# Kernel tuning notes

Measured on AMD Instinct MI355X. Metric: run time of the kernel, lower is better.

Reference implementation:

```python
import math, functools
import jax, jax.numpy as jnp
from jax import lax

D_MODEL = 1024
BATCH = 8
SEQ = 2048
DEPTH = 4
DEC_BATCH = 128
DEC_SEQ = 8
PAST_LEN = 16384

F32 = jnp.float32
N_MIXERS = 4
N_META = 16
CHUNK = 128
EXPAND = 2
D_INNER = EXPAND * D_MODEL
NORM_EPS = 1e-6
L_LRU = (DEPTH + 3) // 4
L_S5 = (DEPTH + 2) // 4
L_RWKV = (DEPTH + 1) // 4
L_RET = DEPTH // 4
LRU_CONV_W = 4
LRU_BLOCKS = 16
LRU_BLOCK = D_INNER // LRU_BLOCKS
LRU_C = 8.0
S5_GROUP = 16
S5_GROUPS = D_INNER // S5_GROUP
S5_STATE = 64
RWKV_HEAD = 64
RWKV_HEADS = D_INNER // RWKV_HEAD
RWKV_DECAY_LORA = 64
RWKV_A_LORA = 64
RWKV_LN_EPS = 64e-5
RET_HEADS = 4
RET_DK = D_MODEL // RET_HEADS
RET_DV = D_INNER // RET_HEADS
ROPE_BASE = 10000.0


def rms_norm(x, g):
    xf = x.astype(F32)
    y = xf * lax.rsqrt(jnp.mean(xf * xf, axis=-1, keepdims=True) + NORM_EPS)
    return (y * g.astype(F32)).astype(x.dtype)


def rope(x, pos):
    half = x.shape[-1] // 2
    inv = ROPE_BASE ** (-jnp.arange(half, dtype=F32) / half)
    ang = pos.astype(F32)[:, None] * inv[None, :]
    cos = jnp.cos(ang)[None, :, None, :]
    sin = jnp.sin(ang)[None, :, None, :]
    x1, x2 = x[..., :half], x[..., half:]
    return jnp.concatenate([x1 * cos - x2 * sin, x2 * cos + x1 * sin], axis=-1)


def _lin_comb(l, r):
    return (l[0] * r[0], r[0] * l[1] + r[1])


def _cmul(ar, ai, br, bi):
    return (ar * br - ai * bi, ar * bi + ai * br)


def _clin_comb(l, r):
    a_r, a_i = _cmul(l[0], l[1], r[0], r[1])
    t_r, t_i = _cmul(r[0], r[1], l[2], l[3])
    return (a_r, a_i, t_r + r[2], t_i + r[3])


def lru_chunk(p, carry, xn, pos0):
    conv_buf, h0 = carry
    b, l, _ = xn.shape
    uz = xn @ p['w_in']
    u, gate = uz[..., :D_INNER], uz[..., D_INNER:]
    ext = jnp.concatenate([conv_buf.astype(u.dtype), u], axis=1)
    cw = p['conv_w']
    xc = p['conv_b'] + sum(ext[:, j:j + l] * cw[j] for j in range(LRU_CONV_W))
    xb = xc.reshape(b, l, LRU_BLOCKS, LRU_BLOCK)
    gate_r = jax.nn.sigmoid((jnp.einsum('blhi,hij->blhj', xb, p['wa']) + p['ba']).astype(F32)).reshape(b, l, D_INNER)
    gate_i = jax.nn.sigmoid((jnp.einsum('blhi,hij->blhj', xb, p['wx']) + p['bx']).astype(F32)).reshape(b, l, D_INNER)
    log_a = -LRU_C * gate_r * jax.nn.softplus(-p['lam'].astype(F32))
    a = jnp.exp(log_a)
    bx = jnp.sqrt(-jnp.expm1(2.0 * log_a)) * gate_i * xc.astype(F32)
    bx = bx.at[:, 0].add(a[:, 0] * h0.astype(F32))
    _, h = lax.associative_scan(_lin_comb, (a, bx), axis=1)
    y = h.astype(xn.dtype) * jax.nn.silu(gate)
    return (ext[:, l:].astype(conv_buf.dtype), h[:, -1].astype(h0.dtype)), y @ p['w_out']


def s5_chunk(p, carry, xn, pos0):
    s_re, s_im = carry
    b, l, _ = xn.shape
    uz = xn @ p['w_in']
    u, gate = uz[..., :D_INNER], uz[..., D_INNER:]
    uf = u.astype(F32)
    dt = jnp.exp(p['log_dt'].astype(F32))[:, None]
    a_re, a_im = p['a_re'].astype(F32), p['a_im'].astype(F32)
    mag = jnp.exp(dt * a_re)
    ang = dt * a_im
    ab_re, ab_im = mag * jnp.cos(ang), mag * jnp.sin(ang)
    den = a_re * a_re + a_im * a_im
    f_re = ((ab_re - 1.0) * a_re + ab_im * a_im) / den
    f_im = (ab_im * a_re - (ab_re - 1.0) * a_im) / den
    b_re, b_im = p['b_re'].astype(F32), p['b_im'].astype(F32)
    bb_re = f_re[..., None] * b_re - f_im[..., None] * b_im
    bb_im = f_re[..., None] * b_im + f_im[..., None] * b_re
    ug = uf.reshape(b, l, S5_GROUPS, S5_GROUP)
    bu_re = jnp.einsum('blgc,gnc->blgn', ug, bb_re)
    bu_im = jnp.einsum('blgc,gnc->blgn', ug, bb_im)
    sr, si = s_re.astype(F32), s_im.astype(F32)
    bu_re = bu_re.at[:, 0].add(ab_re * sr - ab_im * si)
    bu_im = bu_im.at[:, 0].add(ab_re * si + ab_im * sr)
    shp = bu_re.shape
    _, _, x_re, x_im = lax.associative_scan(
        _clin_comb, (jnp.broadcast_to(ab_re, shp), jnp.broadcast_to(ab_im, shp), bu_re, bu_im), axis=1)
    c_re, c_im = p['c_re'].astype(F32), p['c_im'].astype(F32)
    y = jnp.einsum('blgn,gcn->blgc', x_re, c_re) - jnp.einsum('blgn,gcn->blgc', x_im, c_im)
    y = y.reshape(b, l, D_INNER) + p['d'].astype(F32) * uf
    y = jax.nn.gelu(y).astype(xn.dtype)
    y = y * jax.nn.sigmoid(y @ p['glu_w'] + p['glu_b'])
    y = y * jax.nn.silu(gate)
    return (x_re[:, -1].astype(s_re.dtype), x_im[:, -1].astype(s_im.dtype)), y @ p['w_out']


def rwkv_chunk(p, carry, xn, pos0):
    x_prev, s0 = carry
    b, l, _ = xn.shape
    shifted = jnp.concatenate([x_prev[:, None].astype(xn.dtype), xn[:, :-1]], axis=1)
    xx = shifted - xn
    mu = p['mu']
    xr, xw, xk, xv, xa, xg = (xn + xx * mu[n] for n in range(6))
    r = xr @ p['w_r']
    k = xk @ p['w_k']
    v = xv @ p['w_v']
    g = jax.nn.silu(xg @ p['w_g'])
    w_raw = (p['w0'] + jnp.tanh(xw @ p['w1']) @ p['w2']).astype(F32)
    decay = jnp.exp(-jnp.exp(-jax.nn.softplus(-w_raw) - 0.5))
    a = jax.nn.sigmoid((p['a0'] + (xa @ p['a1']) @ p['a2']).astype(F32))
    hd = lambda t: t.astype(F32).reshape(b, l, RWKV_HEADS, RWKV_HEAD)
    per_head = lambda t: t.astype(F32).reshape(RWKV_HEADS, RWKV_HEAD)
    r, k, v, a, decay = hd(r), hd(k), hd(v), hd(a), hd(decay)
    kk = k * per_head(p['k_k'])
    kk = kk * lax.rsqrt(jnp.maximum(jnp.sum(kk * kk, axis=-1, keepdims=True), 1e-24))
    k = k * (1.0 + (a - 1.0) * per_head(p['k_a']))
    tm = lambda t: jnp.swapaxes(t, 0, 1)

    def step(s, inp):
        r_t, w_t, k_t, v_t, a_t, b_t = inp
        sa = jnp.einsum('bhvk,bhk->bhv', s, a_t)
        s = s * w_t[:, :, None, :] + sa[..., None] * b_t[:, :, None, :] + v_t[..., None] * k_t[:, :, None, :]
        return s, jnp.einsum('bhvk,bhk->bhv', s, r_t)

    s_new, y = lax.scan(step, s0.astype(F32), (tm(r), tm(decay), tm(k), tm(v), tm(-kk), tm(kk * a)))
    y = tm(y)
    mean = jnp.mean(y, axis=-1, keepdims=True)
    var = jnp.mean(jnp.square(y - mean), axis=-1, keepdims=True)
    yn = (y - mean) * lax.rsqrt(var + RWKV_LN_EPS) * per_head(p['ln_w']) + per_head(p['ln_b'])
    bonus = jnp.sum(r * k * per_head(p['r_k']), axis=-1, keepdims=True) * v
    out = (yn + bonus).reshape(b, l, D_INNER).astype(xn.dtype) * g
    return (xn[:, -1].astype(x_prev.dtype), s_new.astype(s0.dtype)), out @ p['w_o']


def ret_chunk(p, carry, xn, pos0):
    (s0,) = carry
    b, l, _ = xn.shape
    pos = pos0 + jnp.arange(l, dtype=jnp.int32)
    q = rope((xn @ p['w_q']).astype(F32).reshape(b, l, RET_HEADS, RET_DK), pos)
    k = rope((xn @ p['w_k']).astype(F32).reshape(b, l, RET_HEADS, RET_DK), pos) * (RET_DK ** -0.5)
    v = (xn @ p['w_v']).astype(F32).reshape(b, l, RET_HEADS, RET_DV)
    g = jax.nn.silu(xn @ p['w_g'])
    log_g = jnp.log1p(-jnp.exp2(-5.0 - jnp.arange(RET_HEADS, dtype=F32)))
    n = jnp.arange(l, dtype=F32)
    diff = n[:, None] - n[None, :]
    mask = jnp.where(diff[None] >= 0, jnp.exp(diff[None] * log_g[:, None, None]), 0.0)
    scores = jnp.einsum('blhd,bmhd->bhlm', q, k) * mask
    s0f = s0.astype(F32)
    y = jnp.einsum('bhlm,bmhe->blhe', scores, v)
    y = y + jnp.einsum('blhd,bhde->blhe', q, s0f) * jnp.exp((n[:, None] + 1.0) * log_g)[None, :, :, None]
    kw = k * jnp.exp((l - 1.0 - n)[:, None] * log_g)[None, :, :, None]
    s_new = jnp.exp(l * log_g)[None, :, None, None] * s0f + jnp.einsum('bmhd,bmhe->bhde', kw, v)
    y = y * lax.rsqrt(jnp.mean(y * y, axis=-1, keepdims=True) + NORM_EPS)
    out = y.reshape(b, l, D_INNER).astype(xn.dtype) * g
    return (s_new.astype(s0.dtype),), out @ p['w_o']


def run_prompt(chunk_fn, carry, xn):
    b, t, d = xn.shape
    carry, y_meta = chunk_fn(carry, xn[:, :N_META], 0)
    n_chunks = (t - N_META) // CHUNK
    xc = jnp.swapaxes(xn[:, N_META:].reshape(b, n_chunks, CHUNK, d), 0, 1)
    starts = N_META + CHUNK * jnp.arange(n_chunks, dtype=jnp.int32)

    def body(c, inp):
        start, xk = inp
        return chunk_fn(c, xk, start)

    carry, yc = lax.scan(body, carry, (starts, xc))
    y = jnp.swapaxes(yc, 0, 1).reshape(b, n_chunks * CHUNK, yc.shape[-1])
    return carry, jnp.concatenate([y_meta.astype(y.dtype), y], axis=1)


def prompt_init_carry(m, b):
    z = lambda *s: jnp.zeros(s, F32)
    if m == 0:
        return (z(b, LRU_CONV_W - 1, D_INNER), z(b, D_INNER))
    if m == 1:
        return (z(b, S5_GROUPS, S5_STATE), z(b, S5_GROUPS, S5_STATE))
    if m == 2:
        return (z(b, D_MODEL), z(b, RWKV_HEADS, RWKV_HEAD, RWKV_HEAD))
    return (z(b, RET_HEADS, RET_DK, RET_DV),)


def setup_inputs(seed: int = 0) -> dict:
    key = jax.random.key(seed)
    keys = iter(jax.random.split(key, 96))

    def nrm(shape, scale):
        return scale * jax.random.normal(next(keys), shape, F32)

    def uni(shape, lo, hi):
        return jax.random.uniform(next(keys), shape, F32, lo, hi)

    D, E = D_MODEL, D_INNER
    sd, se = D ** -0.5, E ** -0.5
    u_lam = uni((L_LRU, E), 0.9, 0.999)
    s_lam = u_lam ** (1.0 / LRU_C)
    w0_base = jnp.tile(jnp.linspace(-6.0, -1.0, RWKV_HEAD, dtype=F32), RWKV_HEADS)
    return {
        'x_prompt': nrm((BATCH, SEQ, D), 1.0),
        'x_sample': nrm((DEC_BATCH, DEC_SEQ, D), 1.0),
# ... rest of the reference not shown
```

## Files before the change

### kernel.hip

```cpp
#include <hip/hip_runtime.h>
#include <hip/hip_cooperative_groups.h>
#include <cstdio>
namespace cg = cooperative_groups;

typedef unsigned short bf16_t;
typedef short bf16x8 __attribute__((ext_vector_type(8)));
typedef float f32x4 __attribute__((ext_vector_type(4)));

constexpr int D = 1024, E = 2048, NB = 8, SEQT = 2064, NSB = 128, DSEQ = 8;
constexpr int RP = NB * SEQT;
constexpr int R = RP + NSB * DSEQ;
constexpr int MT = R / 128;
constexpr int RPAD = 17664;
constexpr int NTHREADS = 512;
constexpr int LDS_BYTES = 147456;
constexpr float EPS = 1e-6f;

constexpr size_t O_YP = 0;
constexpr size_t O_YS = O_YP + (size_t)NB * 2048 * D;
constexpr size_t O_P_LRU_CONV = O_YS + (size_t)NSB * DSEQ * D;
constexpr size_t O_P_LRU_H = O_P_LRU_CONV + (size_t)NB * 3 * E;
constexpr size_t O_P_S5_RE = O_P_LRU_H + (size_t)NB * E;
constexpr size_t O_P_S5_IM = O_P_S5_RE + (size_t)NB * 128 * 64;
constexpr size_t O_P_RW_SHIFT = O_P_S5_IM + (size_t)NB * 128 * 64;
// ... 8 lines not shown
constexpr size_t O_S_RET = O_S_RW_WKV + (size_t)NSB * 32 * 64 * 64;

enum { I_XP = 0, I_XS, I_ST_LRU_CONV, I_ST_LRU_H, I_ST_S5_RE, I_ST_S5_IM, I_ST_RW_SHIFT, I_ST_RW_WKV, I_ST_RET, I_META,
       I_NPRE, I_NPOST, I_LRU_WIN, I_LRU_CW, I_LRU_CB, I_LRU_WA, I_LRU_BA, I_LRU_WX, I_LRU_BX, I_LRU_LAM, I_LRU_WOUT,
       I_S5_WIN, I_S5_LOGDT, I_S5_ARE, I_S5_AIM, I_S5_BRE, I_S5_BIM, I_S5_CRE, I_S5_CIM, I_S5_D, I_S5_GLUW, I_S5_GLUB, I_S5_WOUT,
       I_RW_MU, I_RW_WR, I_RW_WK, I_RW_WV, I_RW_WG, I_RW_W0, I_RW_W1, I_RW_W2, I_RW_A0, I_RW_A1, I_RW_A2, I_RW_KK, I_RW_KA,
       I_RW_RK, I_RW_LNW, I_RW_LNB, I_RW_WO, I_RT_WQ, I_RT_WK, I_RT_WV, I_RT_WG, I_RT_WO, N_IN };

enum { W_LRU_IN = 0, W_LRU_G, W_LRU_OUT, W_S5_IN, W_S5_GLU, W_S5_OUT, W_RW_IN, W_RW_L2, W_RW_OUT, W_RT_IN, W_RT_OUT, N_W };
__host__ __device__ constexpr int w_rows(int j) { return j == W_LRU_IN ? 4096 : j == W_LRU_G ? 4096 : j == W_LRU_OUT ? 1024 : j == W_S5_IN ? 4096 : j == W_S5_GLU ? 2048 :
                                 j == W_S5_OUT ? 1024 : j == W_RW_IN ? 8704 : j == W_RW_L2 ? 4096 : j == W_RW_OUT ? 1024 : j == W_RT_IN ? 6144 : 1024; }
__host__ __device__ constexpr int w_k(int j) { return j == W_LRU_IN ? 1024 : j == W_LRU_G ? 128 : j == W_LRU_OUT ? 2048 : j == W_S5_IN ? 1024 : j == W_S5_GLU ? 2048 :
                              j == W_S5_OUT ? 2048 : j == W_RW_IN ? 1024 : j == W_RW_L2 ? 64 : j == W_RW_OUT ? 2048 : j == W_RT_IN ? 1024 : 2048; }

struct Params {
    const float* in[N_IN];
    float* out;
    float* X; float* Z;
    bf16_t* XN; bf16_t* XM;
    float* X2;
    bf16_t* ACT[7];
    bf16_t* L1;
    float* SSP;
    bf16_t* W[N_W];
    unsigned* bar;
};

#define LAS __attribute__((address_space(3)))
typedef float cvt_f32x2 __attribute__((ext_vector_type(2)));
typedef __bf16 cvt_bf16x2 __attribute__((ext_vector_type(2)));
__device__ __forceinline__ unsigned pack2(float a, float b) { const cvt_f32x2 v = {a, b}; const cvt_bf16x2 h = __builtin_convertvector(v, cvt_bf16x2); return __builtin_bit_cast(unsigned, h); }
__device__ __forceinline__ bf16_t f2bf(float f) { return (bf16_t)(pack2(f, f) & 0xffffu); }
__device__ __forceinline__ float bf2f(bf16_t h) { return __uint_as_float(((unsigned)h) << 16); }
__device__ __forceinline__ float bflo(unsigned u) { return __uint_as_float(u << 16); }
__device__ __forceinline__ float bfhi(unsigned u) { return __uint_as_float(u & 0xffff0000u); }
__device__ __forceinline__ float rcpf_(float x) { return __builtin_amdgcn_rcpf(x); }
__device__ __forceinline__ float sigmoidf_(float x) { return rcpf_(1.0f + __expf(-x)); }
__device__ __forceinline__ float siluf_(float x) { return x * rcpf_(1.0f + __expf(-x)); }
__device__ __forceinline__ float tanhf_(float x) { return 1.0f - 2.0f * rcpf_(1.0f + __expf(2.0f * x)); }
__device__ __forceinline__ float softplusf_(float y) { return fmaxf(y, 0.0f) + __logf(1.0f + __expf(-fabsf(y))); }
__device__ __forceinline__ float wave_sum(float v) {
#pragma unroll
    for (int o = 32; o > 0; o >>= 1) v += __shfl_xor(v, o, 64);
    return v;
}
__device__ __forceinline__ void wave_lds_sync() { asm volatile("s_waitcnt lgkmcnt(0)" ::: "memory"); }
__device__ __forceinline__ f32x4 mfma16(bf16x8 a, bf16x8 b, f32x4 c) { return __builtin_amdgcn_mfma_f32_16x16x32_bf16(a, b, c, 0, 0, 0); }
__device__ __forceinline__ int opaque_tid() { int t = threadIdx.x; asm volatile("" : "+v"(t)); return t; }
__device__ __forceinline__ uint2 pack4(f32x4 v) { uint2 r; r.x = pack2(v[0], v[1]); r.y = pack2(v[2], v[3]); return r; }

__device__ __forceinline__ void phase_norm(const Params& p, int mode, int layer, const float* Xs, float* Xd) {
    const int lane = opaque_tid() & 63, wave = opaque_tid() >> 6;
    const int gw = blockIdx.x * 8 + wave, nw = gridDim.x * 8;
    float4 gpv[4], gqv[4];
#pragma unroll
    for (int k = 0; k < 4; ++k) {
        gpv[k] = mode != 0 ? *(const float4*)(p.in[I_NPOST] + (size_t)(layer - 1) * D + k * 256 + lane * 4) : make_float4(0.f, 0.f, 0.f, 0.f);
        gqv[k] = mode != 3 ? *(const float4*)(p.in[I_NPRE] + (size_t)layer * D + k * 256 + lane * 4) : make_float4(0.f, 0.f, 0.f, 0.f);
    }
    for (int r = gw; r < R; r += nw) {
        const bool prompt = r < RP;
        const int b = prompt ? r / SEQT : (r - RP) / DSEQ;
        const int t = prompt ? r % SEQT : (r - RP) % DSEQ;
        float4 x[4];
        if (mode == 0) {
            const float* src = prompt ? (t < 16 ? p.in[I_META] + (size_t)t * D : p.in[I_XP] + ((size_t)b * 2048 + (t - 16)) * D)
                                      : p.in[I_XS] + (size_t)(r - RP) * D;
#pragma unroll
            for (int k = 0; k < 4; ++k) x[k] = *(const float4*)(src + k * 256 + lane * 4);
        } else {
            float4 z[4]; float ss = 0.f;
#pragma unroll
            for (int k = 0; k < 4; ++k) {
                x[k] = *(const float4*)(Xs + (size_t)r * D + k * 256 + lane * 4);
                z[k] = *(const float4*)(p.Z + (size_t)r * D + k * 256 + lane * 4);
                ss += z[k].x * z[k].x + z[k].y * z[k].y + z[k].z * z[k].z + z[k].w * z[k].w;
            }
            ss = wave_sum(ss);
            const float rs = rsqrtf(ss * (1.0f / D) + EPS);
#pragma unroll
            for (int k = 0; k < 4; ++k) {
                const float4 g = gpv[k];
                x[k].x += z[k].x * rs * g.x; x[k].y += z[k].y * rs * g.y; x[k].z += z[k].z * rs * g.z; x[k].w += z[k].w * rs * g.w;
            }
        }
        if (mode == 3) {
            if (prompt) {
                if (t >= 16) {
                    float* dst = p.out + O_YP + ((size_t)b * 2048 + (t - 16)) * D;
#pragma unroll
                    for (int k = 0; k < 4; ++k) *(float4*)(dst + k * 256 + lane * 4) = x[k];
                }
            } else {
                float* dst = p.out + O_YS + (size_t)(r - RP) * D;
#pragma unroll
                for (int k = 0; k < 4; ++k) *(float4*)(dst + k * 256 + lane * 4) = x[k];
            }
            continue;
        }
        float ss2 = 0.f;
#pragma unroll
        for (int k = 0; k < 4; ++k) {
            *(float4*)(Xd + (size_t)r * D + k * 256 + lane * 4) = x[k];
            ss2 += x[k].x * x[k].x + x[k].y * x[k].y + x[k].z * x[k].z + x[k].w * x[k].w;
        }
        ss2 = wave_sum(ss2);
        const float rs2 = rsqrtf(ss2 * (1.0f / D) + EPS);
#pragma unroll
        for (int k = 0; k < 4; ++k) {
            const float4 g = gqv[k];
            uint2 pk; pk.x = pack2(x[k].x * rs2 * g.x, x[k].y * rs2 * g.y); pk.y = pack2(x[k].z * rs2 * g.z, x[k].w * rs2 * g.w);
            *(uint2*)(p.XN + (size_t)r * D + k * 256 + lane * 4) = pk;
        }
    }
}
__device__ __forceinline__ void phase_norm_rwkv(const Params& p, const float* Xs, float* Xd) {
    const int lane = opaque_tid() & 63, wave = opaque_tid() >> 6;
    const int gw = blockIdx.x * 8 + wave, nw = gridDim.x * 8;
    float4 gpv[4], gqv[4], muv[6][4];
#pragma unroll
    for (int k = 0; k < 4; ++k) {
        gpv[k] = *(const float4*)(p.in[I_NPOST] + (size_t)1 * D + k * 256 + lane * 4);
        gqv[k] = *(const float4*)(p.in[I_NPRE] + (size_t)2 * D + k * 256 + lane * 4);
#pragma unroll
        for (int j = 0; j < 6; ++j) {
            const int mi = j == 0 ? 0 : j == 1 ? 2 : j == 2 ? 3 : j == 3 ? 5 : j == 4 ? 1 : 4;
            muv[j][k] = *(const float4*)(p.in[I_RW_MU] + mi * D + k * 256 + lane * 4);
        }
    }
    for (int r0 = gw * 9; r0 < R; r0 += nw * 9) {
    float4 prev[4];
#pragma unroll
    for (int k = 0; k < 4; ++k) prev[k] = make_float4(0.f, 0.f, 0.f, 0.f);
    for (int rr = -1; rr < 9; ++rr) {
        const int r = r0 + rr;
        if (r < 0 || r >= R) continue;
        const bool prompt = r < RP;
        const int b = prompt ? r / SEQT : (r - RP) / DSEQ;
        const int t = prompt ? r % SEQT : (r - RP) % DSEQ;
        const int tlast = prompt ? SEQT - 1 : DSEQ - 1;
        if (rr < 0 && t == tlast) continue;
        float4 x[4], z[4]; float ss = 0.f;
#pragma unroll
        for (int k = 0; k < 4; ++k) {
            x[k] = *(const float4*)(Xs + (size_t)r * D + k * 256 + lane * 4);
            z[k] = *(const float4*)(p.Z + (size_t)r * D + k * 256 + lane * 4);
            ss += z[k].x * z[k].x + z[k].y * z[k].y + z[k].z * z[k].z + z[k].w * z[k].w;
        }
        ss = wave_sum(ss);
        const float rs = rsqrtf(ss * (1.0f / D) + EPS);
        float ss2 = 0.f;
#pragma unroll
        for (int k = 0; k < 4; ++k) {
            const float4 g = gpv[k];
            x[k].x += z[k].x * rs * g.x; x[k].y += z[k].y * rs * g.y; x[k].z += z[k].z * rs * g.z; x[k].w += z[k].w * rs * g.w;
            ss2 += x[k].x * x[k].x + x[k].y * x[k].y + x[k].z * x[k].z + x[k].w * x[k].w;
        }
        ss2 = wave_sum(ss2);
        const float rs2 = rsqrtf(ss2 * (1.0f / D) + EPS);
        float4 xn[4];
#pragma unroll
        for (int k = 0; k < 4; ++k) {
            const float4 g = gqv[k];
            xn[k].x = x[k].x * rs2 * g.x; xn[k].y = x[k].y * rs2 * g.y; xn[k].z = x[k].z * rs2 * g.z; xn[k].w = x[k].w * rs2 * g.w;
        }
        if (rr >= 0) {
            if (t == 0) {
#pragma unroll
                for (int k = 0; k < 4; ++k) prev[k] = prompt ? make_float4(0.f, 0.f, 0.f, 0.f) : *(const float4*)(p.in[I_ST_RW_SHIFT] + (size_t)b * D + k * 256 + lane * 4);
            }
#pragma unroll
            for (int k = 0; k < 4; ++k) {
                const int c = k * 256 + lane * 4;
                *(float4*)(Xd + (size_t)r * D + c) = x[k];
                if (t == tlast) *(float4*)(p.out + (prompt ? O_P_RW_SHIFT : O_S_RW_SHIFT) + (size_t)b * D + c) = xn[k];
                const float4 dx = make_float4(prev[k].x - xn[k].x, prev[k].y - xn[k].y, prev[k].z - xn[k].z, prev[k].w - xn[k].w);
#pragma unroll
                for (int j = 0; j < 6; ++j) {
                    const float4 m = muv[j][k];
                    uint2 pk; pk.x = pack2(xn[k].x + dx.x * m.x, xn[k].y + dx.y * m.y); pk.y = pack2(xn[k].z + dx.z * m.z, xn[k].w + dx.w * m.w);
                    *(uint2*)(p.XM + ((size_t)j * RPAD + r) * D + c) = pk;
                }
            }
        }
#pragma unroll
        for (int k = 0; k < 4; ++k) prev[k] = xn[k];
    }
    }
}

__device__ __forceinline__ const float* wsrc(const Params& p, int job, int nd, int& stride) {
    switch (job) {
    case W_LRU_IN: stride = 4096; return p.in[I_LRU_WIN] + nd;
    case W_LRU_G: {
        const int h = nd >> 8, q = (nd >> 7) & 1, pp = nd & 127, wn = pp >> 6, part = (pp >> 5) & 1, chl = wn * 32 + (pp & 31);
        stride = 128; return (part ? p.in[I_LRU_WX] : p.in[I_LRU_WA]) + (size_t)h * 128 * 128 + q * 64 + chl;
    }
    case W_LRU_OUT: stride = 1024; return p.in[I_LRU_WOUT] + nd;
    case W_S5_IN: stride = 4096; return p.in[I_S5_WIN] + nd;
    case W_S5_GLU: stride = 2048; return p.in[I_S5_GLUW] + nd;
    case W_S5_OUT: stride = 1024; return p.in[I_S5_WOUT] + nd;
    case W_RW_IN: {
        if (nd < 8192) { stride = 2048; const int w = nd >> 11; const float* s = w == 0 ? p.in[I_RW_WR] : w == 1 ? p.in[I_RW_WK] : w == 2 ? p.in[I_RW_WV] : p.in[I_RW_WG]; return s + (nd & 2047); }
        stride = 64;
        if (nd < 8448) { const int c = nd - 8192; return c < 64 ? p.in[I_RW_W1] + c : nullptr; }
        const int c = nd - 8448; return c < 64 ? p.in[I_RW_A1] + c : nullptr;
    }
    case W_RW_L2: stride = 2048; return nd < 2048 ? p.in[I_RW_W2] + nd : p.in[I_RW_A2] + (nd - 2048);
    case W_RW_OUT: stride = 1024; return p.in[I_RW_WO] + nd;
    case W_RT_IN: {
        if (nd < 2048) {
            stride = 1024; return (nd < 1024 ? p.in[I_RT_WQ] : p.in[I_RT_WK]) + (nd & 1023);
        }
        stride = 2048; return nd < 4096 ? p.in[I_RT_WV] + (nd - 2048) : p.in[I_RT_WG] + (nd - 4096);
    }
    default: stride = 1024; return p.in[I_RT_WO] + nd;
    }
}

__device__ __forceinline__ void phase_prep(const Params& p, char* smem) {
    float* tile = (float*)smem;
    const int tid = opaque_tid();
    int total = 0;
#pragma unroll
    for (int j = 0; j < N_W; ++j) total += (w_rows(j) / 64) * (w_k(j) / 64);
    for (int ti = blockIdx.x; ti < total; ti += gridDim.x) {
        int job = 0, rem = ti;
#pragma unroll
        for (int j = 0; j < N_W; ++j) { const int n = (w_rows(j) / 64) * (w_k(j) / 64); if (job == j && rem >= n) { rem -= n; job = j + 1; } }
        int K = 0;
#pragma unroll
        for (int j = 0; j < N_W; ++j) if (job == j) K = w_k(j);
// ... 244 lines not shown
#define PG8_SB(b, h) ((4 + (b) * 2 + (h)) * HTB)
#define PG8_STAGE(bufoff, gbase, voff) do { _Pragma("unroll") for (int _i = 0; _i < 2; ++_i) \
        __builtin_amdgcn_global_load_lds((const unsigned*)((const char*)(gbase) + (voff)[_i]), (LAS unsigned*)(lds + (bufoff) + ldsw + _i * 8192), 16, 0, 0); } while (0)
#define PG8_LDA(dst, b, h) do { _Pragma("unroll") for (int m = 0; m < 4; ++m) _Pragma("unroll") for (int k = 0; k < 2; ++k) dst[m][k] = *(const LAS bf16x8*)(lds + PG8_SA(b, h) + aoff + m * 2048 + k * 1024); } while (0)
#define PG8_LDB(dst, b, h) do { _Pragma("unroll") for (int n = 0; n < 2; ++n) _Pragma("unroll") for (int k = 0; k < 2; ++k) dst[n][k] = *(const LAS bf16x8*)(lds + PG8_SB(b, h) + boff + n * 2048 + k * 1024); } while (0)
#define PG8_MMA(ai, bj, At, Bt) do { __builtin_amdgcn_s_setprio(1); _Pragma("unroll") for (int m = 0; m < 4; ++m) _Pragma("unroll") for (int n = 0; n < 2; ++n) _Pragma("unroll") for (int k = 0; k < 2; ++k) \
        acc[ai][bj][m][n] = __builtin_amdgcn_mfma_f32_16x16x32_bf16(Bt[n][k], At[m][k], acc[ai][bj][m][n], 0, 0, 0); __builtin_amdgcn_s_setprio(0); } while (0)
#define PG8_WAIT_V(n) asm volatile("s_waitcnt vmcnt(" #n ")" ::: "memory")
#define PG8_WAIT_L(n) asm volatile("s_waitcnt lgkmcnt(" #n ")" ::: "memory")
#define PG8_BAR __builtin_amdgcn_s_barrier()
#define PG8_SCHED __builtin_amdgcn_sched_barrier(0)
    Unit cur, nxt; int ui = 0;
    if (!S.next(0, cur)) return;
    f32x4 acc[2][2][4][2];
#pragma unroll
    for (int a = 0; a < 2; ++a)
#pragma unroll
        for (int b = 0; b < 2; ++b)
#pragma unroll
            for (int m = 0; m < 4; ++m)
#pragma unroll
                for (int n = 0; n < 2; ++n) acc[a][b][m][n] = (f32x4){0.f, 0.f, 0.f, 0.f};
    bf16x8 At[4][2], B0[2][2], B1[2][2];
    const char* cA = (const char*)g.A + a_sel(g, cur.pn) + (size_t)cur.pm * tstep; const char* cB = (const char*)g.Bt + (size_t)cur.pn * tstep;
    PG8_STAGE(PG8_SB(0, 0), cB, voffB); PG8_STAGE(PG8_SA(0, 0), cA, voffA); PG8_STAGE(PG8_SB(0, 1), cB + hstep, voffB); PG8_STAGE(PG8_SA(0, 1), cA + hstep, voffA);
    if (wr == 1) PG8_BAR;
    PG8_WAIT_V(4); PG8_BAR;
    PG8_STAGE(PG8_SB(1, 0), cB + kstep, voffB); PG8_STAGE(PG8_SA(1, 0), cA + kstep, voffA); PG8_STAGE(PG8_SB(1, 1), cB + hstep + kstep, voffB);
    PG8_WAIT_V(6); PG8_BAR;
    for (;;) {
        const bool has_next = S.next(ui + 1, nxt);
        const char* nA = has_next ? (const char*)g.A + a_sel(g, nxt.pn) + (size_t)nxt.pm * tstep : cA; const char* nB = has_next ? (const char*)g.Bt + (size_t)nxt.pn * tstep : cB;
        for (int t = 0; t < nt; t += 2) {
            const bool last = (t == nt - 2);
            const char* a1 = cA + (size_t)(t + 1) * kstep;
            const char* a2 = last ? nA : cA + (size_t)(t + 2) * kstep; const char* b2 = last ? nB : cB + (size_t)(t + 2) * kstep;
            const char* a3 = a2 + kstep; const char* b3 = b2 + kstep;
            PG8_LDB(B0, 0, 0); PG8_SCHED; PG8_LDA(At, 0, 0); PG8_STAGE(PG8_SA(1, 1), a1 + hstep, voffA);
            PG8_WAIT_L(8); PG8_BAR; PG8_WAIT_L(0); PG8_MMA(0, 0, At, B0); PG8_BAR; PG8_SCHED;
            PG8_LDB(B1, 0, 1); PG8_STAGE(PG8_SB(0, 0), b2, voffB);
            PG8_BAR; PG8_WAIT_L(0); PG8_MMA(0, 1, At, B1); PG8_BAR;
            PG8_LDA(At, 0, 1); PG8_STAGE(PG8_SA(0, 0), a2, voffA);
            PG8_BAR; PG8_WAIT_L(0); PG8_MMA(1, 0, At, B0); PG8_BAR; PG8_SCHED;
            PG8_STAGE(PG8_SB(0, 1), b2 + hstep, voffB);
            PG8_WAIT_V(6); PG8_BAR; PG8_MMA(1, 1, At, B1); PG8_BAR;
            PG8_LDB(B0, 1, 0); PG8_SCHED; PG8_LDA(At, 1, 0); PG8_STAGE(PG8_SA(0, 1), a2 + hstep, voffA);
            PG8_WAIT_L(8); PG8_BAR; PG8_WAIT_L(0); PG8_MMA(0, 0, At, B0); PG8_BAR; PG8_SCHED;
            PG8_LDB(B1, 1, 1); PG8_STAGE(PG8_SB(1, 0), b3, voffB);
            PG8_BAR; PG8_WAIT_L(0); PG8_MMA(0, 1, At, B1); PG8_BAR;
            PG8_LDA(At, 1, 1); PG8_STAGE(PG8_SA(1, 0), a3, voffA);
            PG8_BAR; PG8_WAIT_L(0); PG8_MMA(1, 0, At, B0); PG8_BAR; PG8_SCHED;
            PG8_STAGE(PG8_SB(1, 1), b3 + hstep, voffB);
            PG8_WAIT_V(6); PG8_BAR; PG8_MMA(1, 1, At, B1); PG8_BAR;
        }
        Ep(acc, cur, wr, wc, fr, fq);
        if (!has_next) break;
#pragma unroll
        for (int a = 0; a < 2; ++a)
#pragma unroll
            for (int b = 0; b < 2; ++b)
#pragma unroll
                for (int m = 0; m < 4; ++m)
#pragma unroll
                    for (int n = 0; n < 2; ++n) acc[a][b][m][n] = (f32x4){0.f, 0.f, 0.f, 0.f};
        cur = nxt; cA = nA; cB = nB; ++ui;
    }
    PG8_WAIT_V(0);
    if (wr == 0) PG8_BAR;
    PG8_BAR;
#undef PG8_SA
#undef PG8_SB
#undef PG8_STAGE
#undef PG8_LDA
#undef PG8_LDB
#undef PG8_MMA
#undef PG8_WAIT_V
#undef PG8_WAIT_L
#undef PG8_BAR
#undef PG8_SCHED
}
}

template <class Op, bool PERM_> struct Pg8Epi {
    static constexpr bool PERM = PERM_;
    Op op;
    __device__ __forceinline__ void operator()(const f32x4 (&acc)[2][2][4][2], const pg8::Unit& u, int wr, int wc, int fr, int fq) const {
#pragma unroll
        for (int ai = 0; ai < 2; ++ai)
#pragma unroll
            for (int m = 0; m < 4; ++m) {
                const int row = u.pm * 256 + ai * 128 + wr * 64 + m * 16 + fr;
                const auto ctx = op.row_ctx(row);
#pragma unroll
                for (int bj = 0; bj < 2; ++bj) {
                    if (PERM) op.call8(row, u.pn * 256 + bj * 128 + wc * 32 + fq * 8, acc[ai][bj][m][0], acc[ai][bj][m][1], ctx);
                    else {
#pragma unroll
                        for (int n = 0; n < 2; ++n) op(row, u.pn * 256 + bj * 128 + wc * 32 + n * 16 + fq * 4, acc[ai][bj][m][n], ctx);
                    }
                }
            }
    }
};
struct Pg8EpiRetIn {
    static constexpr bool PERM = true;
    bf16_t* Q; bf16_t* Kk; bf16_t* V; bf16_t* G;
    __device__ __forceinline__ void operator()(const f32x4 (&acc)[2][2][4][2], const pg8::Unit& u, int wr, int wc, int fr, int fq) const {
        const int nt = u.pn;
        float invf[2][4];
#pragma unroll
        for (int n = 0; n < 2; ++n)
#pragma unroll
            for (int e = 0; e < 4; ++e) invf[n][e] = __builtin_amdgcn_exp2f(-(float)(wc * 32 + fq * 8 + n * 4 + e) * (13.287712379549449f / 128.0f)) * 0.15915494309189535f;
#pragma unroll
        for (int ai = 0; ai < 2; ++ai)
#pragma unroll
            for (int m = 0; m < 4; ++m) {
                const int row = u.pm * 256 + ai * 128 + wr * 64 + m * 16 + fr;
                if (nt >= 8) {
#pragma unroll
                    for (int bj = 0; bj < 2; ++bj)
#pragma unroll
                        for (int n = 0; n < 2; ++n) {
                            f32x4 v = acc[ai][bj][m][n];
                            if (nt >= 16) { v[0] = siluf_(v[0]); v[1] = siluf_(v[1]); v[2] = siluf_(v[2]); v[3] = siluf_(v[3]); }
                            *(uint2*)((nt >= 16 ? G : V) + (size_t)row * E + (nt & 7) * 256 + bj * 128 + wc * 32 + fq * 8 + n * 4) = pack4(v);
                        }
                } else {
                    const int h = nt & 3;
                    const float scl = nt >= 4 ? 0.0625f : 1.0f;
                    bf16_t* dst = nt >= 4 ? Kk : Q;
                    const float pos = (float)(row < RP ? row % SEQT : 16384 + (row - RP) % DSEQ);
#pragma unroll
                    for (int n = 0; n < 2; ++n) {
                        const int d1 = wc * 32 + fq * 8 + n * 4;
                        f32x4 o1, o2;
#pragma unroll
                        for (int e = 0; e < 4; ++e) {
                            const float rev = __builtin_amdgcn_fractf(pos * invf[n][e]);
                            const float sn = __builtin_amdgcn_sinf(rev), cs = __builtin_amdgcn_cosf(rev);
                            const float x1 = acc[ai][0][m][n][e], x2 = acc[ai][1][m][n][e];
                            o1[e] = (x1 * cs - x2 * sn) * scl; o2[e] = (x2 * cs + x1 * sn) * scl;
                        }
                        *(uint2*)(dst + (size_t)row * D + h * 256 + d1) = pack4(o1);
                        *(uint2*)(dst + (size_t)row * D + h * 256 + 128 + d1) = pack4(o2);
                    }
                }
            }
    }
};

template <class Epi>
__device__ __forceinline__ void run_pg8(char* smem, const bf16_t* A, const bf16_t* Bt, int N, int K, const Epi& ep, size_t a_sel_bytes = 0) {
    const int slot = (int)((volatile LAS unsigned*)(smem + LDS_BYTES - 16))[2];
    pg8::StaticOrder so; so.init(RPAD, N, gridDim.x, slot);
    pg8::Gemm g{A, Bt, RPAD, N, K, a_sel_bytes};
    pg8::gemm_phase((LAS unsigned char*)smem, g, so, ep);
}
__device__ __forceinline__ void phase_gemm_inproj(const Params& p, char* smem, int wj, bool lru) {
    Pg8Epi<OpInProj, true> ep{{p.ACT[0], p.ACT[1], p.out, lru}};
    run_pg8(smem, p.XN, p.W[wj], 4096, D, ep);
}
__device__ __forceinline__ void phase_gemm_out(const Params& p, char* smem, int wj, const bf16_t* Y) {
    Pg8Epi<OpZ, false> ep{{p.Z}};
    run_pg8(smem, Y, p.W[wj], D, E, ep);
}
__device__ __forceinline__ void phase_gemm_glu(const Params& p, char* smem) {
    Pg8Epi<OpGlu, true> ep{{p.ACT[2], p.ACT[1], p.ACT[3], p.in[I_S5_GLUB]}};
    run_pg8(smem, p.ACT[2], p.W[W_S5_GLU], E, E, ep);
}
__device__ __forceinline__ void phase_gemm_rwkv_in(const Params& p, char* smem) {
    Pg8Epi<OpRwkvIn, true> ep{{p.ACT[0], p.ACT[1], p.ACT[2], p.ACT[3], p.L1}};
    run_pg8(smem, p.XM, p.W[W_RW_IN], 8704, D, ep, (size_t)RPAD * D * 2);
}
__device__ __forceinline__ void phase_gemm_lora2(const Params& p, char* smem) {
    for (int tile = blockIdx.x; tile < MT * 16; tile += gridDim.x) {
        const int nt = tile / MT, mt = tile % MT;
        ALPlain al{p.L1 + (size_t)mt * 128 * 128 + (nt < 8 ? 0 : 64), 128};
        OldEpi<OpLora2> ep{{p.ACT[4], p.ACT[5], p.in[I_RW_W0], p.in[I_RW_A0]}, mt * 128, nt * 256};
        gemm_tile(smem, al, p.W[W_RW_L2] + (size_t)nt * 256 * 64, 64, 64, ep);
    }
}
__device__ __forceinline__ void phase_gemm_ret_in(const Params& p, char* smem) {
    Pg8EpiRetIn ep{p.ACT[0], p.ACT[1], p.ACT[2], p.ACT[3]};
    run_pg8(smem, p.XN, p.W[W_RT_IN], 6144, D, ep);
}
__device__ __forceinline__ void phase_gemm_ret_out(const Params& p, char* smem) {
    for (int tile = blockIdx.x; tile < MT * 4; tile += gridDim.x) {
        const int nt = tile / MT, mt = tile % MT;
        ALRet al{p.ACT[4] + (size_t)mt * 128 * E, p.ACT[3] + (size_t)mt * 128 * E, p.SSP + (size_t)mt * 128 * 64, {0.f, 0.f}};
        OldEpi<OpZ> ep{{p.Z}, mt * 128, nt * 256};
        gemm_tile(smem, al, p.W[W_RT_OUT] + (size_t)nt * 256 * E, E, E, ep);
    }
}

__device__ __forceinline__ void lru_uload(uint4 (&ubuf)[7], const bf16_t* U, int bg, int c, int rg, int h, int cgp) {
    const int nrows = c < 16 ? 128 : 16;
    const int lr = rg * 4;
#pragma unroll
    for (int jj = 0; jj < 7; ++jj) {
        const int tt = c * 128 + lr - 3 + jj;
        ubuf[jj] = make_uint4(0u, 0u, 0u, 0u);
        if (lr < nrows && tt >= 0) ubuf[jj] = *(const uint4*)(U + (size_t)(bg * SEQT + tt) * E + h * 128 + cgp * 8);
    }
}
__device__ __forceinline__ void phase_lru(const Params& p, char* smem) {
    bf16_t* Al = (bf16_t*)smem;
    bf16_t* Bl = Al + 128 * 136;
    float* SA = (float*)(smem + 2 * 128 * 136 * 2);
    float* SB = SA + 128 * 64;
    float* SEG = SB + 128 * 64;
    float* CAR = SEG + 2 * 8 * 64;
    float* CWL = CAR + 128;
    float* EPL = CWL + 640;
    const int tid = opaque_tid(), lane = tid & 63, wave = tid >> 6, l15 = lane & 15, quad = lane >> 4;
    const int wm = wave >> 1, wn = wave & 1;
    const bf16_t* U = p.ACT[0]; const bf16_t* SG = p.ACT[1]; bf16_t* Y = p.ACT[2];
    for (int item = blockIdx.x; item < 512; item += gridDim.x) {
        const bool sample = item >= 256;
        const int it = item & 255, bg = it >> 5, h = (it >> 1) & 15, q = it & 1;
        const int chbase = h * 128 + q * 64;
#pragma unroll
        for (int i = 0; i < 4; ++i) {
            const int idx = tid + i * 512, row = idx >> 4, ch = idx & 15;
            *(uint4*)(Bl + row * 136 + ch * 8) = *(const uint4*)(p.W[W_LRU_G] + (size_t)(h * 256 + q * 128 + row) * 128 + ch * 8);
        }
        if (tid < 128) {
            CAR[tid] = 0.f;
            const int kch = h * 128 + tid;
#pragma unroll
            for (int j = 0; j < 4; ++j) CWL[j * 128 + tid] = p.in[I_LRU_CW][j * E + kch];
            CWL[4 * 128 + tid] = p.in[I_LRU_CB][kch];
        } else if (tid < 192) {
            const int cl = tid - 128, ch = chbase + cl;
            EPL[cl] = p.in[I_LRU_BA][ch]; EPL[64 + cl] = p.in[I_LRU_BX][ch]; EPL[128 + cl] = softplusf_(-p.in[I_LRU_LAM][ch]);
        }
        const int cgp = tid & 15, rg = tid >> 4;
        const int ntiles = sample ? 1 : 17;
        float hc = 0.f;
        uint4 ubuf[7];
        if (!sample) lru_uload(ubuf, U, bg, 0, rg, h, cgp);
        __syncthreads();
        for (int c = 0; c < ntiles; ++c) {
            const int nrows = sample ? 128 : (c < 16 ? 128 : 16);
#pragma unroll
            for (int ps = 0; ps < 2; ++ps) {
// ... 508 lines not shown
            {
                const int ti = wave >> 1, t_abs = ti * 16 + l15;
#pragma unroll
                for (int s2 = 0; s2 < 2; ++s2) {
                    const int si = (wave & 1) * 2 + s2;
                    f32x4 acc = (f32x4){0.f, 0.f, 0.f, 0.f};
#pragma unroll
                    for (int kb = 0; kb < 8; ++kb) {
                        const bf16x8 kf = *(const bf16x8*)(Kl + (si * 16 + l15) * 264 + kb * 32 + quad * 8);
                        const bf16x8 qf = *(const bf16x8*)(Ql + (ti * 16 + l15) * 264 + kb * 32 + quad * 8);
                        acc = mfma16(kf, qf, acc);
                    }
                    f32x4 pv;
#pragma unroll
                    for (int e = 0; e < 4; ++e) { const int s_abs = si * 16 + quad * 4 + e; pv[e] = s_abs <= t_abs ? acc[e] * exp2f((float)(t_abs - s_abs) * lg2) : 0.f; }
                    *(uint2*)(Pl + t_abs * 72 + si * 16 + quad * 4) = pack4(pv);
                }
            }
            __syncthreads();
#pragma unroll
            for (int i4 = 0; i4 < 4; ++i4) {
                const int row = lane, kc = (wave + i4 * 8) * 8;
                const float wgt = row < Lv ? exp2f((float)(Lv - 1 - row) * lg2) : 0.f;
                const uint4 kv = kq[i4];
                Kl[(kc + 0) * 72 + row] = f2bf(bflo(kv.x) * wgt); Kl[(kc + 1) * 72 + row] = f2bf(bfhi(kv.x) * wgt);
                Kl[(kc + 2) * 72 + row] = f2bf(bflo(kv.y) * wgt); Kl[(kc + 3) * 72 + row] = f2bf(bfhi(kv.y) * wgt);
                Kl[(kc + 4) * 72 + row] = f2bf(bflo(kv.z) * wgt); Kl[(kc + 5) * 72 + row] = f2bf(bfhi(kv.z) * wgt);
                Kl[(kc + 6) * 72 + row] = f2bf(bflo(kv.w) * wgt); Kl[(kc + 7) * 72 + row] = f2bf(bfhi(kv.w) * wgt);
            }
            __syncthreads();
            {
                const int ti = wave >> 1, t_abs = ti * 16 + l15;
                const float dec = exp2f((float)(t_abs + 1) * lg2);
                float ssq = 0.f;
#pragma unroll
                for (int d2 = 0; d2 < 2; ++d2) {
                    const int dvt = (wave & 1) * 2 + d2;
                    f32x4 a1 = (f32x4){0.f, 0.f, 0.f, 0.f}, a2 = a1;
#pragma unroll
                    for (int kb = 0; kb < 2; ++kb) {
                        const bf16x8 vf = *(const bf16x8*)(VT + (dvt * 16 + l15) * 72 + kb * 32 + quad * 8);
                        const bf16x8 pf = *(const bf16x8*)(Pl + (ti * 16 + l15) * 72 + kb * 32 + quad * 8);
                        a1 = mfma16(vf, pf, a1);
                    }
#pragma unroll
                    for (int kb = 0; kb < 8; ++kb) {
                        const bf16x8 sf = *(const bf16x8*)(ST + (dvt * 16 + l15) * 264 + kb * 32 + quad * 8);
                        const bf16x8 qf = *(const bf16x8*)(Ql + (ti * 16 + l15) * 264 + kb * 32 + quad * 8);
                        a2 = mfma16(sf, qf, a2);
                    }
                    f32x4 yv;
#pragma unroll
                    for (int e = 0; e < 4; ++e) { yv[e] = a1[e] + dec * a2[e]; ssq += yv[e] * yv[e]; }
                    if (t_abs < Lv) *(uint2*)(Y + (size_t)(row0 + c0 + t_abs) * E + h * 512 + s * 64 + dvt * 16 + quad * 4) = pack4(yv);
                }
                ssq += __shfl_xor(ssq, 16, 64); ssq += __shfl_xor(ssq, 32, 64);
                if (quad == 0 && t_abs < Lv) p.SSP[(size_t)(row0 + c0 + t_abs) * 64 + h * 16 + s * 2 + (wave & 1)] = ssq;
            }
            {
                const float dL = exp2f((float)Lv * lg2);
#pragma unroll
                for (int i = 0; i < 2; ++i)
#pragma unroll
                    for (int j = 0; j < 4; ++j) accS[i][j] *= dL;
#pragma unroll
                for (int kb = 0; kb < 2; ++kb) {
                    bf16x8 kf[2], vf[4];
#pragma unroll
                    for (int i = 0; i < 2; ++i) kf[i] = *(const bf16x8*)(Kl + (wave * 32 + i * 16 + l15) * 72 + kb * 32 + quad * 8);
#pragma unroll
                    for (int j = 0; j < 4; ++j) vf[j] = *(const bf16x8*)(VT + (j * 16 + l15) * 72 + kb * 32 + quad * 8);
#pragma unroll
                    for (int i = 0; i < 2; ++i)
#pragma unroll
                        for (int j = 0; j < 4; ++j) accS[i][j] = mfma16(kf[i], vf[j], accS[i][j]);
                }
            }
            __syncthreads();
#pragma unroll
            for (int i = 0; i < 2; ++i)
#pragma unroll
                for (int j = 0; j < 4; ++j) *(uint2*)(ST + (j * 16 + l15) * 264 + wave * 32 + i * 16 + quad * 4) = pack4(accS[i][j]);
        }
        float* dst = p.out + (sample ? O_S_RET : O_P_RET);
#pragma unroll
        for (int i = 0; i < 2; ++i)
#pragma unroll
            for (int j = 0; j < 4; ++j)
#pragma unroll
                for (int e = 0; e < 4; ++e) dst[sbase + (size_t)(i * 16 + e) * 512 + j * 16] = accS[i][j][e];
        __syncthreads();
    }
}

#define XB_TMO      128
#define XB_XCNT(j)  (256  + 64 * (j))
#define XB_XSUB(j)  (1280 + 64 * (j))
#define XB_XGEN(j)  (2304 + 64 * (j))
#define XB_TOP      3328
#define XB_TOPGEN   3392
#define XCD_BAR_WORDS 3456
#define XB_SPIN_CAP (1u << 22)
__device__ __forceinline__ unsigned xb_ld(unsigned* p)              { return __hip_atomic_load(p, __ATOMIC_RELAXED, __HIP_MEMORY_SCOPE_AGENT); }
__device__ __forceinline__ unsigned xb_add(unsigned* p, unsigned v) { return __hip_atomic_fetch_add(p, v, __ATOMIC_RELAXED, __HIP_MEMORY_SCOPE_AGENT); }
__device__ __forceinline__ unsigned xb_xcc_id() { return (unsigned)__builtin_amdgcn_s_getreg((3 << 11) | 20) & 0xFu; }
#define XB_SPIN(cond, bar) do { unsigned _sp = 0; while (cond) { __builtin_amdgcn_s_sleep(1); \
    if ((++_sp & 255u) == 0u) { if (xb_ld(&(bar)[XB_TMO])) break; if (_sp > XB_SPIN_CAP) { atomicAdd(&(bar)[XB_TMO], 1u); break; } } } } while (0)
// ... 136 lines not shown
```

Measured before the change: 3.439 ms.

## Move retention out-projection onto pipelined pg8 GEMM with per-head norm rescale

The retention output projection moves off the old gemm_tile path, which applied the group norm and gate inside the A-loader, and onto the pipelined pg8 GEMM. The gate multiply moves into the retention scan's Y store. Per-head RMS scales are precomputed into LDS, and accumulators are rescaled at each head boundary of the K loop, with the final head's scale applied in the epilogue. The norm phases also drop register-cached weight vectors and reload them per row, which lowers register pressure but adds repeated global loads.

Result: faster. 3.364 ms (-2.2%).

```diff
diff --git a/kernel.hip b/kernel.hip
--- a/kernel.hip
+++ b/kernel.hip
@@ -84,12 +84,6 @@
 __device__ __forceinline__ void phase_norm(const Params& p, int mode, int layer, const float* Xs, float* Xd) {
     const int lane = opaque_tid() & 63, wave = opaque_tid() >> 6;
     const int gw = blockIdx.x * 8 + wave, nw = gridDim.x * 8;
-    float4 gpv[4], gqv[4];
-#pragma unroll
-    for (int k = 0; k < 4; ++k) {
-        gpv[k] = mode != 0 ? *(const float4*)(p.in[I_NPOST] + (size_t)(layer - 1) * D + k * 256 + lane * 4) : make_float4(0.f, 0.f, 0.f, 0.f);
-        gqv[k] = mode != 3 ? *(const float4*)(p.in[I_NPRE] + (size_t)layer * D + k * 256 + lane * 4) : make_float4(0.f, 0.f, 0.f, 0.f);
-    }
     for (int r = gw; r < R; r += nw) {
         const bool prompt = r < RP;
         const int b = prompt ? r / SEQT : (r - RP) / DSEQ;
@@ -110,9 +104,10 @@
             }
             ss = wave_sum(ss);
             const float rs = rsqrtf(ss * (1.0f / D) + EPS);
+            const float* gp = p.in[I_NPOST] + (size_t)(layer - 1) * D;
 #pragma unroll
             for (int k = 0; k < 4; ++k) {
-                const float4 g = gpv[k];
+                const float4 g = *(const float4*)(gp + k * 256 + lane * 4);
                 x[k].x += z[k].x * rs * g.x; x[k].y += z[k].y * rs * g.y; x[k].z += z[k].z * rs * g.z; x[k].w += z[k].w * rs * g.w;
             }
         }
@@ -138,9 +133,10 @@
         }
         ss2 = wave_sum(ss2);
         const float rs2 = rsqrtf(ss2 * (1.0f / D) + EPS);
+        const float* gq = p.in[I_NPRE] + (size_t)layer * D;
 #pragma unroll
         for (int k = 0; k < 4; ++k) {
-            const float4 g = gqv[k];
+            const float4 g = *(const float4*)(gq + k * 256 + lane * 4);
             uint2 pk; pk.x = pack2(x[k].x * rs2 * g.x, x[k].y * rs2 * g.y); pk.y = pack2(x[k].z * rs2 * g.z, x[k].w * rs2 * g.w);
             *(uint2*)(p.XN + (size_t)r * D + k * 256 + lane * 4) = pk;
         }
@@ -149,17 +145,8 @@
 __device__ __forceinline__ void phase_norm_rwkv(const Params& p, const float* Xs, float* Xd) {
     const int lane = opaque_tid() & 63, wave = opaque_tid() >> 6;
     const int gw = blockIdx.x * 8 + wave, nw = gridDim.x * 8;
-    float4 gpv[4], gqv[4], muv[6][4];
-#pragma unroll
-    for (int k = 0; k < 4; ++k) {
-        gpv[k] = *(const float4*)(p.in[I_NPOST] + (size_t)1 * D + k * 256 + lane * 4);
-        gqv[k] = *(const float4*)(p.in[I_NPRE] + (size_t)2 * D + k * 256 + lane * 4);
-#pragma unroll
-        for (int j = 0; j < 6; ++j) {
-            const int mi = j == 0 ? 0 : j == 1 ? 2 : j == 2 ? 3 : j == 3 ? 5 : j == 4 ? 1 : 4;
-            muv[j][k] = *(const float4*)(p.in[I_RW_MU] + mi * D + k * 256 + lane * 4);
-        }
-    }
+    const float* gp = p.in[I_NPOST] + (size_t)1 * D;
+    const float* gq = p.in[I_NPRE] + (size_t)2 * D;
     for (int r0 = gw * 9; r0 < R; r0 += nw * 9) {
     float4 prev[4];
 #pragma unroll
@@ -184,7 +171,7 @@
         float ss2 = 0.f;
 #pragma unroll
         for (int k = 0; k < 4; ++k) {
-            const float4 g = gpv[k];
+            const float4 g = *(const float4*)(gp + k * 256 + lane * 4);
             x[k].x += z[k].x * rs * g.x; x[k].y += z[k].y * rs * g.y; x[k].z += z[k].z * rs * g.z; x[k].w += z[k].w * rs * g.w;
             ss2 += x[k].x * x[k].x + x[k].y * x[k].y + x[k].z * x[k].z + x[k].w * x[k].w;
         }
@@ -193,7 +180,7 @@
         float4 xn[4];
 #pragma unroll
         for (int k = 0; k < 4; ++k) {
-            const float4 g = gqv[k];
+            const float4 g = *(const float4*)(gq + k * 256 + lane * 4);
             xn[k].x = x[k].x * rs2 * g.x; xn[k].y = x[k].y * rs2 * g.y; xn[k].z = x[k].z * rs2 * g.z; xn[k].w = x[k].w * rs2 * g.w;
         }
         if (rr >= 0) {
@@ -209,7 +196,8 @@
                 const float4 dx = make_float4(prev[k].x - xn[k].x, prev[k].y - xn[k].y, prev[k].z - xn[k].z, prev[k].w - xn[k].w);
 #pragma unroll
                 for (int j = 0; j < 6; ++j) {
-                    const float4 m = muv[j][k];
+                    const int mi = j == 0 ? 0 : j == 1 ? 2 : j == 2 ? 3 : j == 3 ? 5 : j == 4 ? 1 : 4;
+                    const float4 m = *(const float4*)(p.in[I_RW_MU] + mi * D + c);
                     uint2 pk; pk.x = pack2(xn[k].x + dx.x * m.x, xn[k].y + dx.y * m.y); pk.y = pack2(xn[k].z + dx.z * m.z, xn[k].w + dx.w * m.w);
                     *(uint2*)(p.XM + ((size_t)j * RPAD + r) * D + c) = pk;
                 }
@@ -560,8 +548,25 @@
             PG8_BAR; PG8_WAIT_L(0); PG8_MMA(1, 0, At, B0); PG8_BAR; PG8_SCHED;
             PG8_STAGE(PG8_SB(1, 1), b3 + hstep, voffB);
             PG8_WAIT_V(6); PG8_BAR; PG8_MMA(1, 1, At, B1); PG8_BAR;
-        }
-        Ep(acc, cur, wr, wc, fr, fq);
+            if constexpr (Epi::HEAD_RESCALE) {
+                if ((t & 7) == 6 && !last) {
+                    const LAS float* sc = (const LAS float*)(lds + 131072) + (ui & 1) * 1024 + (t >> 3);
+#pragma unroll
+                    for (int ai = 0; ai < 2; ++ai)
+#pragma unroll
+                        for (int m = 0; m < 4; ++m) {
+                            const int r = ai * 128 + wr * 64 + m * 16 + fr;
+                            const float ratio = sc[r * 4] * __builtin_amdgcn_rcpf(sc[r * 4 + 1]);
+#pragma unroll
+                            for (int bj = 0; bj < 2; ++bj)
+#pragma unroll
+                                for (int n = 0; n < 2; ++n) acc[ai][bj][m][n] *= ratio;
+                        }
+                }
+            }
+        }
+        if constexpr (Epi::HEAD_RESCALE) Ep.call_ui(acc, cur, ui, wr, wc, fr, fq, lds);
+        else Ep(acc, cur, wr, wc, fr, fq);
         if (!has_next) break;
 #pragma unroll
         for (int a = 0; a < 2; ++a)
@@ -590,7 +595,7 @@
 }
 
 template <class Op, bool PERM_> struct Pg8Epi {
-    static constexpr bool PERM = PERM_;
+    static constexpr bool PERM = PERM_, HEAD_RESCALE = false;
     Op op;
     __device__ __forceinline__ void operator()(const f32x4 (&acc)[2][2][4][2], const pg8::Unit& u, int wr, int wc, int fr, int fq) const {
 #pragma unroll
@@ -611,7 +616,7 @@
     }
 };
 struct Pg8EpiRetIn {
-    static constexpr bool PERM = true;
+    static constexpr bool PERM = true, HEAD_RESCALE = false;
     bf16_t* Q; bf16_t* Kk; bf16_t* V; bf16_t* G;
     __device__ __forceinline__ void operator()(const f32x4 (&acc)[2][2][4][2], const pg8::Unit& u, int wr, int wc, int fr, int fq) const {
         const int nt = u.pn;
@@ -658,6 +663,25 @@
     }
 };
 
+struct Pg8EpiRetOut {
+    static constexpr bool PERM = false, HEAD_RESCALE = true;
+    float* Z;
+    __device__ __forceinline__ void call_ui(const f32x4 (&acc)[2][2][4][2], const pg8::Unit& u, int ui, int wr, int wc, int fr, int fq, LAS unsigned char* lds) const {
+        const LAS float* sc = (const LAS float*)(lds + 131072) + (ui & 1) * 1024 + 3;
+#pragma unroll
+        for (int ai = 0; ai < 2; ++ai)
+#pragma unroll
+            for (int m = 0; m < 4; ++m) {
+                const int r = ai * 128 + wr * 64 + m * 16 + fr;
+                const float s3 = sc[r * 4];
+                float* rp = Z + (size_t)(u.pm * 256 + r) * D + u.pn * 256 + wc * 32 + fq * 4;
+#pragma unroll
+                for (int bj = 0; bj < 2; ++bj)
+#pragma unroll
+                    for (int n = 0; n < 2; ++n) *(f32x4*)(rp + bj * 128 + n * 16) = acc[ai][bj][m][n] * s3;
+            }
+    }
+};
 template <class Epi>
 __device__ __forceinline__ void run_pg8(char* smem, const bf16_t* A, const bf16_t* Bt, int N, int K, const Epi& ep, size_t a_sel_bytes = 0) {
     const int slot = (int)((volatile LAS unsigned*)(smem + LDS_BYTES - 16))[2];
@@ -694,12 +718,34 @@
     run_pg8(smem, p.XN, p.W[W_RT_IN], 6144, D, ep);
 }
 __device__ __forceinline__ void phase_gemm_ret_out(const Params& p, char* smem) {
-    for (int tile = blockIdx.x; tile < MT * 4; tile += gridDim.x) {
-        const int nt = tile / MT, mt = tile % MT;
-        ALRet al{p.ACT[4] + (size_t)mt * 128 * E, p.ACT[3] + (size_t)mt * 128 * E, p.SSP + (size_t)mt * 128 * 64, {0.f, 0.f}};
-        OldEpi<OpZ> ep{{p.Z}, mt * 128, nt * 256};
-        gemm_tile(smem, al, p.W[W_RT_OUT] + (size_t)nt * 256 * E, E, E, ep);
-    }
+    const int slot = (int)((volatile LAS unsigned*)(smem + LDS_BYTES - 16))[2];
+    pg8::StaticOrder so; so.init(RPAD, D, gridDim.x, slot);
+    {
+        float* sc = (float*)(smem + 131072);
+        const int tid = opaque_tid(), r = tid >> 1, h0 = (tid & 1) * 2;
+#pragma unroll
+        for (int ui = 0; ui < 2; ++ui) {
+            pg8::Unit u;
+            if (so.next(ui, u)) {
+                const int row = u.pm * 256 + r;
+#pragma unroll
+                for (int hh = 0; hh < 2; ++hh) {
+                    float scale = 1.0f;
+                    if (row < R) {
+                        const float* q = p.SSP + (size_t)row * 64 + (h0 + hh) * 16;
+                        const float4 a = *(const float4*)q, b = *(const float4*)(q + 4), c = *(const float4*)(q + 8), d = *(const float4*)(q + 12);
+                        const float tot = a.x + a.y + a.z + a.w + b.x + b.y + b.z + b.w + c.x + c.y + c.z + c.w + d.x + d.y + d.z + d.w;
+                        scale = rsqrtf(tot * (1.0f / 512.0f) + EPS);
+                    }
+                    sc[ui * 1024 + r * 4 + h0 + hh] = scale;
+                }
+            }
+        }
+    }
+    __syncthreads();
+    pg8::Gemm g{p.ACT[4], p.W[W_RT_OUT], RPAD, D, E, 0};
+    Pg8EpiRetOut ep{p.Z};
+    pg8::gemm_phase((LAS unsigned char*)smem, g, so, ep);
 }
 
 __device__ __forceinline__ void lru_uload(uint4 (&ubuf)[7], const bf16_t* U, int bg, int c, int rg, int h, int cgp) {
@@ -1314,7 +1360,12 @@
                     f32x4 yv;
 #pragma unroll
                     for (int e = 0; e < 4; ++e) { yv[e] = a1[e] + dec * a2[e]; ssq += yv[e] * yv[e]; }
-                    if (t_abs < Lv) *(uint2*)(Y + (size_t)(row0 + c0 + t_abs) * E + h * 512 + s * 64 + dvt * 16 + quad * 4) = pack4(yv);
+                    if (t_abs < Lv) {
+                        const size_t yo = (size_t)(row0 + c0 + t_abs) * E + h * 512 + s * 64 + dvt * 16 + quad * 4;
+                        const uint2 gg = *(const uint2*)(p.ACT[3] + yo);
+                        yv[0] *= bflo(gg.x); yv[1] *= bfhi(gg.x); yv[2] *= bflo(gg.y); yv[3] *= bfhi(gg.y);
+                        *(uint2*)(Y + yo) = pack4(yv);
+                    }
                 }
                 ssq += __shfl_xor(ssq, 16, 64); ssq += __shfl_xor(ssq, 32, 64);
                 if (quad == 0 && t_abs < Lv) p.SSP[(size_t)(row0 + c0 + t_abs) * 64 + h * 16 + s * 2 + (wave & 1)] = ssq;
```
